# Kernel tuning notes

Hardware: AMD Instinct MI355X
Metric: run time of the kernel (lower is better)

## Reference

```python
"""Hybrid diffusion / flow-matching backbone: DEPTH layers of a parallel-head-group trunk over latent tokens with an un-noised context prefix.

Each layer: adaLN-modulated RMSNorm -> ONE combined input projection whose columns are split among three head groups
(A: FNet 2-D Fourier mixing, 4 channel groups x 64; B: Conformer convolution module, 256 ch; C: 2-D neighbourhood attention,
8 heads x 64) -> concat -> ONE output projection -> gated residual; then adaLN-modulated RMSNorm -> squared-ReLU MLP -> gated residual.
Context tokens use the same weights, are modulated by c_ctx, and read only context tokens; latent NA queries attend in one softmax
to their clamped 2-D grid window plus all context keys.

Inputs:  x (BATCH, SEQ, D_MODEL), c (BATCH, D_MODEL), ctx (BATCH, CTX_LEN, D_MODEL), c_ctx (D_MODEL,), per-layer weights stacked on DEPTH.
Output:  (BATCH, SEQ, D_MODEL) latent stream after the final RMSNorm.
"""
import jax, jax.numpy as jnp
from jax import lax
import numpy as np

D_MODEL = 1024
BATCH = 8
SEQ = 2048
DEPTH = 2

GRID_W = 64
CTX_LEN = 256
D_FOURIER = 256
FOURIER_GROUPS = 4
D_CONV = 256
CONV_WIDTH = 31
N_NA_HEADS = 8
NA_HEAD_DIM = 64
D_NA = N_NA_HEADS * NA_HEAD_DIM
WIN_ROWS = 8
WIN_COLS = 16
QKV_START = D_FOURIER + 2 * D_CONV
KV_START = QKV_START + D_NA
D_IN = QKV_START + 3 * D_NA
D_MIX = D_FOURIER + D_CONV + D_NA
D_FF = 4 * D_MODEL
N_MOD = 6
RMS_EPS = 1e-6
LN_EPS = 1e-5


def rms_norm(x, g):
    xf = x.astype(jnp.float32)
    y = xf * lax.rsqrt(jnp.mean(xf * xf, axis=-1, keepdims=True) + RMS_EPS)
    return (y * g.astype(jnp.float32)).astype(x.dtype)


def layer_norm(x, g, b):
    xf = x.astype(jnp.float32)
    mu = jnp.mean(xf, axis=-1, keepdims=True)
    var = jnp.mean(jnp.square(xf - mu), axis=-1, keepdims=True)
    y = (xf - mu) * lax.rsqrt(var + LN_EPS)
    return (y * g.astype(jnp.float32) + b.astype(jnp.float32)).astype(x.dtype)


def modulate(x, shift, scale):
    return x * (1 + scale) + shift


def split_heads(u):
    b, l, _ = u.shape
    qkv = u[..., QKV_START:].reshape(b, l, 3, N_NA_HEADS, NA_HEAD_DIM)
    return u[..., :D_FOURIER], u[..., D_FOURIER:QKV_START], qkv[:, :, 0], qkv[:, :, 1], qkv[:, :, 2]


def fourier_mix(u, w):
    b, l, _ = u.shape
    ug = u.reshape(b, l, FOURIER_GROUPS, D_FOURIER // FOURIER_GROUPS).astype(jnp.float32)
    f = jnp.fft.fftn(ug, axes=(1, 3), norm="ortho").real
    return f.reshape(b, l, D_FOURIER).astype(u.dtype) @ w


def conv_module(u, dw_w, dw_b, ln_g, ln_b, pw_w, pw_b):
    a, gt = jnp.split(u, 2, axis=-1)
    v = a * jax.nn.sigmoid(gt)
    pad = CONV_WIDTH // 2
    v = lax.conv_general_dilated(v, dw_w[:, None, :].astype(v.dtype), window_strides=(1,), padding=[(pad, pad)],
                                 dimension_numbers=("NWC", "WIO", "NWC"), feature_group_count=D_CONV) + dw_b
    v = jax.nn.silu(layer_norm(v, ln_g, ln_b))
    return v @ pw_w + pw_b


def context_attention(q, k, v):
    s = jnp.einsum("bqhd,bkhd->bhqk", q, k).astype(jnp.float32) * (NA_HEAD_DIM ** -0.5)
    p = jax.nn.softmax(s, axis=-1).astype(v.dtype)
    o = jnp.einsum("bhqk,bkhd->bqhd", p, v)
    return o.reshape(q.shape[0], q.shape[1], D_NA)


def neighbourhood_attention(q, k, v, k_ctx, v_ctx, rpb):
    b, l, h, dh = q.shape
    rows = l // GRID_W
    kr = min(WIN_ROWS, rows)
    r = np.arange(rows)
    row_start = np.clip(r - kr // 2, 0, rows - kr)
    key_rows = row_start[:, None] + np.arange(kr)[None, :]
    col = np.arange(GRID_W)
    col_start = np.clip(col - WIN_COLS // 2, 0, GRID_W - WIN_COLS)
    col_valid = (col[None, :] >= col_start[:, None]) & (col[None, :] < col_start[:, None] + WIN_COLS)
    row_off = key_rows - r[:, None] + (WIN_ROWS - 1)
    col_off = np.clip(col[None, :] - col[:, None] + (WIN_COLS - 1), 0, 2 * WIN_COLS - 2)
    bias = rpb[:, row_off[:, :, None, None], col_off[None, None]].astype(jnp.float32)
    bias = jnp.where(jnp.asarray(col_valid)[None, None, None], bias, -jnp.inf)
    bias = bias.transpose(0, 1, 3, 2, 4).reshape(h, rows, GRID_W, kr * GRID_W)
    qg = q.reshape(b, rows, GRID_W, h, dh)
    kg = k.reshape(b, rows, GRID_W, h, dh)[:, key_rows].reshape(b, rows, kr * GRID_W, h, dh)
    vg = v.reshape(b, rows, GRID_W, h, dh)[:, key_rows].reshape(b, rows, kr * GRID_W, h, dh)
    scale = NA_HEAD_DIM ** -0.5
    s_loc = jnp.einsum("brqhd,brkhd->bhrqk", qg, kg).astype(jnp.float32) * scale + bias[None]
    s_ctx = jnp.einsum("brqhd,bchd->bhrqc", qg, k_ctx).astype(jnp.float32) * scale
    p = jax.nn.softmax(jnp.concatenate([s_loc, s_ctx], axis=-1), axis=-1).astype(v.dtype)
    n_loc = kr * GRID_W
    o = (jnp.einsum("bhrqk,brkhd->brqhd", p[..., :n_loc], vg)
         + jnp.einsum("bhrqc,bchd->brqhd", p[..., n_loc:], v_ctx))
    return o.reshape(b, l, D_NA)


def setup_inputs(seed: int = 0) -> dict:
    key = jax.random.key(seed)
    ks = jax.random.split(key, 24)

    def nrm(k, shape, scale):
        return jax.random.normal(k, shape, jnp.float32) * scale

    return {
        "x": nrm(ks[0], (BATCH, SEQ, D_MODEL), 1.0),
        "c": nrm(ks[1], (BATCH, D_MODEL), 1.0),
        "ctx": nrm(ks[2], (BATCH, CTX_LEN, D_MODEL), 1.0),
        "c_ctx": nrm(ks[3], (D_MODEL,), 1.0),
        "ada_w": nrm(ks[4], (DEPTH, D_MODEL, N_MOD * D_MODEL), D_MODEL ** -0.5),
        "ada_b": nrm(ks[5], (DEPTH, N_MOD * D_MODEL), 0.02),
        "norm1_g": 1.0 + nrm(ks[6], (DEPTH, D_MODEL), 0.05),
        "norm2_g": 1.0 + nrm(ks[7], (DEPTH, D_MODEL), 0.05),
        "w_in": nrm(ks[8], (DEPTH, D_MODEL, D_IN), D_MODEL ** -0.5),
        "w_fourier": nrm(ks[9], (DEPTH, D_FOURIER, D_FOURIER), D_FOURIER ** -0.5),
        "conv_dw_w": nrm(ks[10], (DEPTH, CONV_WIDTH, D_CONV), CONV_WIDTH ** -0.5),
        "conv_dw_b": nrm(ks[11], (DEPTH, D_CONV), 0.02),
        "conv_norm_g": 1.0 + nrm(ks[12], (DEPTH, D_CONV), 0.05),
        "conv_norm_b": nrm(ks[13], (DEPTH, D_CONV), 0.02),
        "conv_pw_w": nrm(ks[14], (DEPTH, D_CONV, D_CONV), D_CONV ** -0.5),
        "conv_pw_b": nrm(ks[15], (DEPTH, D_CONV), 0.02),
        "na_rpb": nrm(ks[16], (DEPTH, N_NA_HEADS, 2 * WIN_ROWS - 1, 2 * WIN_COLS - 1), 0.1),
        "w_out": nrm(ks[17], (DEPTH, D_MIX, D_MODEL), D_MIX ** -0.5),
        "mlp_w1": nrm(ks[18], (DEPTH, D_MODEL, D_FF), D_MODEL ** -0.5),
        "mlp_w2": nrm(ks[19], (DEPTH, D_FF, D_MODEL), D_FF ** -0.5),
        "final_norm_g": 1.0 + nrm(ks[20], (D_MODEL,), 0.05),
    }


def reference(x, c, ctx, c_ctx, ada_w, ada_b, norm1_g, norm2_g, w_in, w_fourier, conv_dw_w, conv_dw_b,
              conv_norm_g, conv_norm_b, conv_pw_w, conv_pw_b, na_rpb, w_out, mlp_w1, mlp_w2, final_norm_g):
    h_lat, h_ctx = x, ctx
    b = x.shape[0]
    n_ctx = ctx.shape[1]
    for i in range(DEPTH):
        last = i == DEPTH - 1
        conv_p = (conv_dw_w[i], conv_dw_b[i], conv_norm_g[i], conv_norm_b[i], conv_pw_w[i], conv_pw_b[i])
        mod = (jax.nn.silu(c) @ ada_w[i] + ada_b[i])[:, None, :]
        sh1, sc1, g1, sh2, sc2, g2 = jnp.split(mod, N_MOD, axis=-1)
        n_ctx_mod = (2 if last else N_MOD) * D_MODEL
        mod_c = (jax.nn.silu(c_ctx) @ ada_w[i][:, :n_ctx_mod] + ada_b[i][:n_ctx_mod])[None, None, :]
        mods_c = jnp.split(mod_c, n_ctx_mod // D_MODEL, axis=-1)

        hn_ctx = modulate(rms_norm(h_ctx, norm1_g[i]), mods_c[0], mods_c[1])
        if last:
            kv = (hn_ctx @ w_in[i][:, KV_START:]).reshape(b, n_ctx, 2, N_NA_HEADS, NA_HEAD_DIM)
            k_ctx, v_ctx = kv[:, :, 0], kv[:, :, 1]
        else:
            uf_c, uc_c, q_ctx, k_ctx, v_ctx = split_heads(hn_ctx @ w_in[i])
            mix_ctx = jnp.concatenate([fourier_mix(uf_c, w_fourier[i]), conv_module(uc_c, *conv_p),
                                       context_attention(q_ctx, k_ctx, v_ctx)], axis=-1)

        hn_lat = modulate(rms_norm(h_lat, norm1_g[i]), sh1, sc1)
        uf, uc, q, k, v = split_heads(hn_lat @ w_in[i])
        mix_lat = jnp.concatenate([fourier_mix(uf, w_fourier[i]), conv_module(uc, *conv_p),
                                   neighbourhood_attention(q, k, v, k_ctx, v_ctx, na_rpb[i])], axis=-1)
        h_lat = h_lat + g1 * (mix_lat @ w_out[i])

        hn = modulate(rms_norm(h_lat, norm2_g[i]), sh2, sc2)
        h_lat = h_lat + g2 * (jnp.square(jax.nn.relu(hn @ mlp_w1[i])) @ mlp_w2[i])

        if not last:
            h_ctx = h_ctx + mods_c[2] * (mix_ctx @ w_out[i])
            hn_c2 = modulate(rms_norm(h_ctx, norm2_g[i]), mods_c[3], mods_c[4])
            h_ctx = h_ctx + mods_c[5] * (jnp.square(jax.nn.relu(hn_c2 @ mlp_w1[i])) @ mlp_w2[i])
    return rms_norm(h_lat, final_norm_g)
```

## Files before the change

kernel.hip:

```cpp
#include <hip/hip_runtime.h>
#include <hip/hip_cooperative_groups.h>
#include <cstdio>
#include <cstdint>
namespace cg = cooperative_groups;
namespace pg8 {
#define PG8_LAS __attribute__((address_space(3)))
typedef unsigned short bf16_t;
typedef short bf16x8 __attribute__((ext_vector_type(8)));
typedef float f32x4 __attribute__((ext_vector_type(4)));
typedef unsigned u32x4 __attribute__((ext_vector_type(4)));
constexpr int BM = 256, BK = 64, HALF = 128, HTB = HALF * BK * 2  , STAGE_BYTES = 8 * HTB, NXCD = 8, WGM = 8;

__host__ __device__ __forceinline__ int lds_byte(int r, int c) { const int st = (r >> 4) * 2 + (c >> 5), rr = r & 15, cc = c & 31, ob = rr * 64 + cc * 2; return st * 1024 + (ob ^ (((ob >> 9) & 1) << 5)); }
__host__ __device__ __forceinline__ void stage_rc(int b, int& R, int& C) { const int st = b / 1024, sb = b % 1024, swz = sb ^ (((sb >> 9) & 1) << 5); R = (st >> 1) * 16 + swz / 64; C = (st & 1) * 32 + (swz % 64) / 2; }
__host__ __device__ __forceinline__ int perm32(int rho) { const int n = rho >> 4, i = rho & 15; return 8 * (i >> 2) + 4 * n + (i & 3); }

struct Unit { int pm, pn, ko; };
struct Gemm { const bf16_t* A; const bf16_t* Bt; int M, N, K; };

struct StaticOrder {
    int nM, nN, nwg, G, c;
    __host__ __device__ void init(int M, int N, int G_, int c_) { nM = M / BM; nN = N / BM; nwg = nM * nN; G = G_; c = c_; }
    __host__ __device__ bool next(int i, Unit& u) const {
        const long L = (long)i * G + c; if (L >= nwg) return false;
// ... 268 lines not shown
            return;
        }
        if (mode == M_RES1 || mode == M_RES2) {
            const bool first = (mode == M_RES1 && layer == 0);
            const int row0 = u.pm * 256; const bool lat = row0 < TL; const int r2 = lat ? row0 : row0 - TL, midx = lat ? (row0 >> 11) : 8;
            const gfloat* srcb = lat ? (first ? p.in(0) : (const gfloat*)p.out()) : (first ? p.in(2) : (const gfloat*)(ws + WS_HCTX));
            gfloat* dstb = lat ? p.out() : (gfloat*)(ws + WS_HCTX);
            const gchar* s = (const gchar*)(srcb + (size_t)r2 * D + u.pn * 256);
            gchar* d = (gchar*)(dstb + (size_t)r2 * D + u.pn * 256);
            const gfloat* gp = (const gfloat*)(ws + WS_MODS) + (size_t)layer * 9 * 6144 + (mode == M_RES1 ? 2 : 5) * D + midx * 6144 + u.pn * 256 + wc * 32 + 8 * fq;
            const unsigned loff = (unsigned)((wr * 64 + fr) * D + wc * 32 + 8 * fq) * 4u;
            f32x4 gv[2][2];
#pragma unroll
            for (int bj = 0; bj < 2; ++bj)
#pragma unroll
                for (int n = 0; n < 2; ++n) gv[bj][n] = *(const GAS f32x4*)(gp + bj * 128 + 4 * n);
#pragma unroll
            for (int ai = 0; ai < 2; ++ai)
#pragma unroll
                for (int m = 0; m < 4; ++m) { const size_t ro = (size_t)((ai * 128 + m * 16) * D) * 4u;
#pragma unroll
                    for (int bj = 0; bj < 2; ++bj) {
                        const f32x4 x0 = *(const GAS f32x4*)(s + ro + bj * 512 + loff), x1 = *(const GAS f32x4*)(s + ro + bj * 512 + 16 + loff);
                        *(GAS f32x4*)(d + ro + bj * 512 + loff) = x0 + gv[bj][0] * acc[ai][bj][m][0];
                        *(GAS f32x4*)(d + ro + bj * 512 + 16 + loff) = x1 + gv[bj][1] * acc[ai][bj][m][1]; } }
            return;
        }
        gbf16* base; int ld; const gfloat* bias = nullptr;
        if (mode == M_URM) {
            if (u.pn >= 4) { store_kfrag(acc, (gbf16*)(ws + WS_KT) + (size_t)(u.pm * 64 + (u.pn - 4) * 4) * 2048, wr, wc, fr, fq); return; }
            ld = URM; base = (gbf16*)(ws + WS_URM) + (size_t)(u.pm * 256) * URM + u.pn * 256; }
        else if (mode == M_HID) { ld = DFF; base = (gbf16*)(ws + WS_HID) + (size_t)(u.pm * 256) * DFF + u.pn * 256; }
        else if (mode == M_SWAP) {
            if (u.pm != 0) { store_vfrag(acc, (gbf16*)(ws + WS_VT) + (size_t)(u.pn * 64 + (u.pm - 7) * 4) * 2048, wr, wc, fr, fq); return; }
            const int tok0 = u.pn * 256; const bool lat = tok0 < TL;
            const int bb = lat ? (tok0 >> 11) : ((tok0 - TL) >> 8), l0 = lat ? (tok0 & (SEQ - 1)) : 0; ld = lat ? SEQ : CTX;
            base = (gbf16*)(ws + (lat ? WS_UTL : WS_UTC)) + (size_t)(bb * 256) * ld + l0;
        } else if (mode == M_DFTL || mode == M_DFTC) {
            const int L = mode == M_DFTL ? SEQ : CTX, lshift = mode == M_DFTL ? 11 : 8, rowbase = mode == M_DFTL ? 0 : TL;
            const int row0 = u.pm * 256, cs = row0 >> lshift, lp0 = row0 & (L - 1);
            ld = 512; base = (gbf16*)(ws + WS_G12) + (size_t)(rowbase + u.pn * L + lp0) * 512 + cs * 256;
        } else {
            ld = D; base = (gbf16*)(ws + WS_MIX) + (size_t)(u.pm * 256) * D + (mode == M_MIXC ? 256 : 0);
            if (mode == M_MIXC) bias = p.in(15) + layer * 256;
        }
        if (mode == M_HID) store_tile_bf16<1>(acc, base, ld, nullptr, wr, wc, fr, fq);
        else store_tile_bf16<0>(acc, base, ld, bias, wr, wc, fr, fq);
    }
};
DI void run_gemm(LAS unsigned char* lds, const gbf16* A, const gbf16* Bt, int K, int Kext, const Sched& S, int mode, int layer, PP p, const int tid) {
    pg8::Gemm g{(const bf16*)A, (const bf16*)Bt, Kext, 0, K}; UEpi e{mode, layer, p};
    pg8::gemm_phase<UEpi, Sched, true, true>(lds, g, S, e, tid);
}
#define XB_TMO      128
#define XB_XCNT(j)  (256  + 64 * (j))
#define XB_XSUB(j)  (1280 + 64 * (j))
#define XB_XGEN(j)  (2304 + 64 * (j))
#define XB_TOP      3328
#define XB_TOPGEN   3392
#define XCD_BAR_WORDS 3456
#define XB_SPIN_CAP (1u << 18)

__device__ __forceinline__ unsigned xb_ld(unsigned* p)              { return __hip_atomic_load(p, __ATOMIC_RELAXED, __HIP_MEMORY_SCOPE_AGENT); }
__device__ __forceinline__ unsigned xb_add(unsigned* p, unsigned v) { return __hip_atomic_fetch_add(p, v, __ATOMIC_RELAXED, __HIP_MEMORY_SCOPE_AGENT); }
__device__ __forceinline__ unsigned xb_xcc_id() { return (unsigned)__builtin_amdgcn_s_getreg((3 << 11) | 20) & 0xFu; }
#define XB_SPIN(cond, bar) do { unsigned _sp = 0; while (cond) { __builtin_amdgcn_s_sleep(1); \
    if ((++_sp & 255u) == 0u) { if (xb_ld(&(bar)[XB_TMO])) break; if (_sp > XB_SPIN_CAP) { atomicAdd(&(bar)[XB_TMO], 1u); break; } } } } while (0)

struct XcdBarrier {
    unsigned* bar; unsigned x;
    volatile LAS unsigned* st;
};

__device__ __forceinline__ XcdBarrier xcd_barrier_post(unsigned* bar, volatile LAS unsigned* st) {
    XcdBarrier b; b.bar = bar; b.x = xb_xcc_id(); b.st = st;
    if (threadIdx.x == 0) (void)xb_add(&bar[XB_XCNT(b.x)], 1u);
    return b;
}
__device__ __forceinline__ void xcd_barrier_complete(unsigned* bar, unsigned x, unsigned& nloc, unsigned& nx) {
    const unsigned G = gridDim.x * gridDim.y * gridDim.z;
    unsigned sum, cnt, mine, sp = 0u;
    for (;;) {
        sum = 0u; cnt = 0u; mine = 0u;
#pragma unroll
        for (unsigned j = 0; j < 16; ++j) { const unsigned c = xb_ld(&bar[XB_XCNT(j)]); sum += c; cnt += (c > 0u) ? 1u : 0u; mine = (j == x) ? c : mine; }
        if (sum == G) break;
        __builtin_amdgcn_s_sleep(1);
        if ((++sp & 255u) == 0u) { if (xb_ld(&bar[XB_TMO])) break; if (sp > XB_SPIN_CAP) { atomicAdd(&bar[XB_TMO], 1u); break; } }
    }
    nloc = mine > 0u ? mine : 1u; nx = cnt > 0u ? cnt : 1u;
}

__device__ __forceinline__ void xcd_barrier(const XcdBarrier& b) {
    asm volatile("s_waitcnt vmcnt(0)" ::: "memory");
    __syncthreads();
    if (threadIdx.x == 0) {
        unsigned* bar = b.bar;
        __builtin_amdgcn_s_waitcnt(0);
        unsigned nloc = b.st[0], nx = b.st[1];
        if (nloc == 0u) { xcd_barrier_complete(bar, b.x, nloc, nx); b.st[0] = nloc; b.st[1] = nx; }
        const unsigned old = xb_add(&bar[XB_XSUB(b.x)], 1u);
        const unsigned gen = old / nloc;
        if (old + 1u == (gen + 1u) * nloc) {
            __builtin_amdgcn_fence(__ATOMIC_RELEASE, "agent");
            asm volatile("s_waitcnt vmcnt(0)" ::: "memory");
            const unsigned og = xb_add(&bar[XB_TOP], 1u);
            const unsigned tg = og / nx;
            if (og + 1u == (tg + 1u) * nx) xb_add(&bar[XB_TOPGEN], 1u);
            else XB_SPIN(xb_ld(&bar[XB_TOPGEN]) == tg, bar);
            __builtin_amdgcn_fence(__ATOMIC_ACQUIRE, "agent");
            xb_add(&bar[XB_XGEN(b.x)], 1u);
            asm volatile("s_waitcnt vmcnt(0)" ::: "memory");
        } else {
            XB_SPIN(xb_ld(&bar[XB_XGEN(b.x)]) == gen, bar);
            __builtin_amdgcn_fence(__ATOMIC_ACQUIRE, "agent");
            asm volatile("s_waitcnt vmcnt(0)" ::: "memory");
        }
    }
    __syncthreads();
}

DI void phase_mods(const PP p, LAS unsigned char* lds, const int tid_, const int bid_) {
    const int tid = tid_, lane = tid & 63, wave = tid >> 6;
    LAS float* s = (LAS float*)lds;
    LAS float* red = (LAS float*)(lds + 36864);
    gfloat* mods = (gfloat*)(p.ws() + WS_MODS);
    for (int i = tid; i < 9 * 1024; i += 512) { const int j = i >> 10, k = i & 1023; const float v = j < 8 ? p.in(1)[j * 1024 + k] : p.in(3)[k]; s[i] = v / (1.f + expf(-v)); }
    __syncthreads();
    for (int item = bid_; item < 192; item += gridDim.x) {
        const int layer = item / 96, cgp = item % 96, col = cgp * 64 + lane;
        const gfloat* W = p.in(4) + (size_t)layer * 1024 * 6144 + col;
        float acc[9];
#pragma unroll
        for (int j = 0; j < 9; ++j) acc[j] = 0.f;
        const int k0 = wave * 128;
#pragma unroll 32
        for (int k = k0; k < k0 + 128; ++k) { const float w = W[(size_t)k * 6144];
#pragma unroll
            for (int j = 0; j < 9; ++j) acc[j] += s[j * 1024 + k] * w; }
#pragma unroll
        for (int j = 0; j < 9; ++j) red[(wave * 9 + j) * 64 + lane] = acc[j];
        __syncthreads();
        for (int t = tid; t < 576; t += 512) { const int j = t >> 6, l = t & 63; float v = p.in(5)[layer * 6144 + cgp * 64 + l];
#pragma unroll
            for (int w = 0; w < 8; ++w) v += red[(w * 9 + j) * 64 + l];
            mods[(size_t)(layer * 9 + j) * 6144 + cgp * 64 + l] = v; }
        __syncthreads();
    }
}
DI void make_tables(const PP p, const int tid_, const int bid_) {
    gbf16* DL = (gbf16*)(p.ws() + WS_DFTL); gbf16* DC = (gbf16*)(p.ws() + WS_DFTC);
    const int gt = bid_ * 512 + tid_, NT = gridDim.x * 512;
    for (int i = gt; i < 4096 * 256; i += NT) { const int row = i >> 8, l0 = (i & 255) * 8, cs = row >> 11, lp = row & 2047;
        float v[8];
#pragma unroll
        for (int e = 0; e < 8; ++e) { const int ph = (lp * (l0 + e)) & 2047; const float x = (float)ph * (1.f / 1024.f); v[e] = (cs ? sinpif(x) : cospif(x)) * 0.022097086912079608f; }
        u32x4 w; w.x = pk2(v[0], v[1]); w.y = pk2(v[2], v[3]); w.z = pk2(v[4], v[5]); w.w = pk2(v[6], v[7]);
        *(GAS u32x4*)(DL + (size_t)row * 2048 + l0) = w; }
    for (int i = gt; i < 512 * 32; i += NT) { const int row = i >> 5, l0 = (i & 31) * 8, cs = row >> 8, lp = row & 255;
        float v[8];
#pragma unroll
        for (int e = 0; e < 8; ++e) { const int ph = (lp * (l0 + e)) & 255; const float x = (float)ph * (1.f / 128.f); v[e] = (cs ? sinpif(x) : cospif(x)) * 0.0625f; }
        u32x4 w; w.x = pk2(v[0], v[1]); w.y = pk2(v[2], v[3]); w.z = pk2(v[4], v[5]); w.w = pk2(v[6], v[7]);
        *(GAS u32x4*)(DC + (size_t)row * 256 + l0) = w; }
}
DI void transpose_item(const gfloat* W, int K, int N, gbf16* WT, LAS float* scr, int item, int lane) {
    const int nblk = N / 32, kb = item / nblk, nb = item % nblk, k0 = 64 * kb, n0 = 32 * nb;
#pragma unroll 8
    for (int i = 0; i < 32; ++i) { const int kk = 2 * i + (lane >> 5); scr[kk * 33 + (lane & 31)] = W[(size_t)(k0 + kk) * N + n0 + (lane & 31)]; }
    LDS_WAIT(); asm volatile("" ::: "memory");
    const int c = lane & 7;
#pragma unroll
    for (int j = 0; j < 4; ++j) { const int n = (lane >> 3) + 8 * j; const LAS float* sp = scr + (8 * c) * 33 + n;
        u32x4 o; o.x = pk2(sp[0 * 33], sp[1 * 33]); o.y = pk2(sp[2 * 33], sp[3 * 33]); o.z = pk2(sp[4 * 33], sp[5 * 33]); o.w = pk2(sp[6 * 33], sp[7 * 33]);
        *(GAS u32x4*)(WT + (size_t)(n0 + n) * K + k0 + 8 * c) = o; }
    LDS_WAIT(); asm volatile("" ::: "memory");
}
DI void conv_weights(const PP p, int layer, LAS unsigned char* lds, const int tid_, const int bid_) {
    const int lane = tid_ & 63, wave = tid_ >> 6;
    LAS float* scr = (LAS float*)(lds + 57344 + wave * 8448);
    const int gw = bid_ * 8 + wave, NGW = gridDim.x * 8;
    const gfloat* Win = p.in(8) + (size_t)layer * D * DIN; const gfloat* Wout = p.in(17) + (size_t)layer * D * D;
    const gfloat* W1 = p.in(18) + (size_t)layer * D * DFF; const gfloat* W2 = p.in(19) + (size_t)layer * DFF * D; const gfloat* Wpw = p.in(14) + (size_t)layer * 256 * 256;
    gbf16* WinT = (gbf16*)(p.ws() + WS_WIN); gbf16* WoutT = (gbf16*)(p.ws() + WS_WOUT); gbf16* W1T = (gbf16*)(p.ws() + WS_W1); gbf16* W2T = (gbf16*)(p.ws() + WS_W2); gbf16* WpwT = (gbf16*)(p.ws() + WS_WPW);
    constexpr int I_IN = 16 * 72, I_OUT = 16 * 32, I_1 = 16 * 128, I_2 = 64 * 32, I_PW = 4 * 8, NIT = I_IN + I_OUT + I_1 + I_2 + I_PW;
    for (int it = gw; it < NIT; it += NGW) {
        int r = it;
        if (r < I_IN) { transpose_item(Win, D, DIN, WinT, scr, r, lane); continue; } r -= I_IN;
        if (r < I_OUT) { transpose_item(Wout, D, D, WoutT, scr, r, lane); continue; } r -= I_OUT;
        if (r < I_1) { transpose_item(W1, D, DFF, W1T, scr, r, lane); continue; } r -= I_1;
        if (r < I_2) { transpose_item(W2, DFF, D, W2T, scr, r, lane); continue; } r -= I_2;
        transpose_item(Wpw, 256, 256, WpwT, scr, r, lane);
    }
    const gfloat* Wf = p.in(9) + (size_t)layer * 256 * 256; gbf16* Wf2t = (gbf16*)(p.ws() + WS_WF2);
    for (int o = bid_ * 512 + tid_; o < 256 * 512; o += gridDim.x * 512) {
        const int n = o >> 9, k = o & 511, cs = k >> 8, g = (k >> 6) & 3, j = k & 63;
        float acc = 0.f;
        for (int jp = 0; jp < 64; ++jp) { const float x = (float)((j * jp) & 63) * (1.f / 32.f); const float t = cs ? sinpif(x) : cospif(x); acc += t * Wf[(size_t)(g * 64 + jp) * 256 + n]; }
        acc *= cs ? -0.125f : 0.125f;
        Wf2t[(size_t)n * 512 + k] = (bf16)(pk2(acc, 0.f) & 0xffffu);
    }
}
DI void phase_norm(const PP p, int layer, int which, int nrows, const int tid_, const int bid_) {
    const int lane = tid_ & 63, wave = tid_ >> 6;
    const int gw = bid_ * 8 + wave, NGW = gridDim.x * 8;
    const bool first = (layer == 0 && which == 0);
    const gfloat* hl = first ? p.in(0) : p.out(); const gfloat* hc = first ? p.in(2) : (const gfloat*)(p.ws() + WS_HCTX);
    const gfloat* g = p.in(which ? 7 : 6) + layer * D;
    const gfloat* mods = (const gfloat*)(p.ws() + WS_MODS) + (size_t)layer * 9 * 6144 + (which ? 3 : 0) * D;
    gbf16* hn = (gbf16*)(p.ws() + WS_HN);
    for (int row = gw; row < nrows; row += NGW) {
        const gfloat* src = row < TL ? hl + (size_t)row * D : hc + (size_t)(row - TL) * D;
        const int midx = row < TL ? (row >> 11) : 8;
        f32x4 v[4]; float ss = 0.f;
#pragma unroll
        for (int jj = 0; jj < 4; ++jj) v[jj] = *(const GAS f32x4*)(src + 4 * (lane + 64 * jj));
        if (!first && row >= TL) {
            const gfloat* sd = (const gfloat*)(p.ws() + WS_SIDE) + (size_t)(row - TL) * D; gfloat* hw = (gfloat*)(p.ws() + WS_HCTX) + (size_t)(row - TL) * D;
#pragma unroll
            for (int jj = 0; jj < 4; ++jj) { const int k = 4 * (lane + 64 * jj);
                v[jj] += (*(const GAS f32x4*)(sd + k) + *(const GAS f32x4*)(sd + 2 * 1024 * 1024 + k)) + *(const GAS f32x4*)(sd + 4 * 1024 * 1024 + k);
                *(GAS f32x4*)(hw + k) = v[jj]; } }
#pragma unroll
        for (int jj = 0; jj < 4; ++jj) ss += (v[jj].x * v[jj].x + v[jj].y * v[jj].y) + (v[jj].z * v[jj].z + v[jj].w * v[jj].w);
        const float rinv = 1.f / sqrtf(wave_sum(ss) * (1.f / D) + 1e-6f);
#pragma unroll
        for (int jj = 0; jj < 4; ++jj) { const int k = 4 * (lane + 64 * jj);
            const f32x4 gg = *(const GAS f32x4*)(g + k), sh = *(const GAS f32x4*)(mods + midx * 6144 + k), sc = *(const GAS f32x4*)(mods + midx * 6144 + D + k);
            const f32x4 y = (v[jj] * rinv * gg) * (sc + 1.f) + sh;
            u32x2 w; w.x = pk2(y.x, y.y); w.y = pk2(y.z, y.w);
            *(GAS u32x2*)(hn + (size_t)row * D + k) = w; }
    }
}
DI void phase_final(const PP p, const int tid_, const int bid_) {
    const int lane = tid_ & 63, wave = tid_ >> 6;
    const int gw = bid_ * 8 + wave, NGW = gridDim.x * 8;
    const gfloat* g = p.in(20);
    for (int row = gw; row < TL; row += NGW) {
        gfloat* src = p.out() + (size_t)row * D;
        f32x4 v[4]; float ss = 0.f;
#pragma unroll
        for (int jj = 0; jj < 4; ++jj) { v[jj] = *(const GAS f32x4*)(src + 4 * (lane + 64 * jj)); ss += (v[jj].x * v[jj].x + v[jj].y * v[jj].y) + (v[jj].z * v[jj].z + v[jj].w * v[jj].w); }
        const float rinv = 1.f / sqrtf(wave_sum(ss) * (1.f / D) + 1e-6f);
#pragma unroll
        for (int jj = 0; jj < 4; ++jj) { const int k = 4 * (lane + 64 * jj); const f32x4 gg = *(const GAS f32x4*)(g + k); *(GAS f32x4*)(src + k) = v[jj] * rinv * gg; }
    }
}
DI void conv_tile(const PP p, int layer, int seqbase, int L, int t0, LAS unsigned char* lds, const int tid_, const int bid_) {
    int tid = tid_; asm volatile("" : "+v"(tid));
    const int lane = tid & 63;
    LAS float* vt = (LAS float*)lds;
    LAS float* red1 = (LAS float*)(lds + 98304);
    LAS float* red2 = (LAS float*)(lds + 98304 + 1024);
    const gbf16* Urm = (const gbf16*)(p.ws() + WS_URM);
    gbf16* cva = (gbf16*)(p.ws() + WS_CVA);
    __syncthreads();
    for (int idx = tid; idx < 94 * 32; idx += 512) { const int tt = idx >> 5, c8 = (idx & 31) * 8, pos = t0 - 15 + tt;
        float v[8];
        if (pos >= 0 && pos < L) { const gbf16* rp = Urm + (size_t)(seqbase + pos) * URM + c8; const bf16x8 a8 = *(const GAS bf16x8*)rp, g8 = *(const GAS bf16x8*)(rp + 256);
#pragma unroll
            for (int e = 0; e < 8; ++e) { const float a = bf2f(a8[e]), gt = bf2f(g8[e]); v[e] = a / (1.f + __expf(-gt)); } }
        else {
#pragma unroll
            for (int e = 0; e < 8; ++e) v[e] = 0.f; }
        *(LAS f32x4*)(vt + tt * 256 + c8) = (f32x4){v[0], v[1], v[2], v[3]}; *(LAS f32x4*)(vt + tt * 256 + c8 + 4) = (f32x4){v[4], v[5], v[6], v[7]}; }
    __syncthreads();
    const int c = tid & 255, th = tid >> 8, wq = (tid >> 6) & 3;
    const gfloat* dw = p.in(10) + (size_t)layer * 31 * 256 + c;
    float w[31];
#pragma unroll
    for (int tap = 0; tap < 31; ++tap) w[tap] = dw[tap * 256];
    const float bias = p.in(11)[layer * 256 + c], lg = p.in(12)[layer * 256 + c], lb = p.in(13)[layer * 256 + c];
    for (int ch = 0; ch < 4; ++ch) {
        const int tb = th * 32 + ch * 8;
        float o[8];
#pragma unroll
        for (int e = 0; e < 8; ++e) { float acc = bias;
#pragma unroll
            for (int tap = 0; tap < 31; ++tap) acc += w[tap] * vt[(tb + e + tap) * 256 + c];
            o[e] = acc; }
#pragma unroll
        for (int e = 0; e < 8; ++e) { const float s1 = wave_sum(o[e]); if (lane == 0) red1[(tb + e) * 4 + wq] = s1; }
        __syncthreads();
#pragma unroll
        for (int e = 0; e < 8; ++e) { const LAS float* r = red1 + (tb + e) * 4; const float mean = ((r[0] + r[1]) + (r[2] + r[3])) * (1.f / 256.f); o[e] -= mean;
            const float s2 = wave_sum(o[e] * o[e]); if (lane == 0) red2[(tb + e) * 4 + wq] = s2; }
        __syncthreads();
#pragma unroll
        for (int e = 0; e < 8; ++e) { const LAS float* r = red2 + (tb + e) * 4; const float var = ((r[0] + r[1]) + (r[2] + r[3])) * (1.f / 256.f);
            const float y = o[e] / sqrtf(var + 1e-5f) * lg + lb; const float z = y / (1.f + __expf(-y));
            cva[(size_t)(seqbase + t0 + tb + e) * 256 + c] = (bf16)(pk2(z, 0.f) & 0xffffu); }
    }
}
#define MFMA32(a, b, c) __builtin_amdgcn_mfma_f32_32x32x16_bf16((a), (b), (c), 0, 0, 0)
DI void attn_load(const gchar* KtB, const gchar* VtB, int tile, int b, int h, int rs, int lane, bf16x8 (&kf)[4], bf16x8 (&vf)[2][2]) {
    const int tileg = tile >= 8 ? (b * 64 + rs * 2 + (tile - 8)) : (TL / 32 + b * 8 + tile);
    const unsigned off = (unsigned)((tileg * 8 + h) * 2048 + lane * 8) * 2u;
#pragma unroll
    for (int ks = 0; ks < 4; ++ks) kf[ks] = *(const GAS bf16x8*)(KtB + off + ks * 1024);
#pragma unroll
    for (int dt = 0; dt < 2; ++dt)
#pragma unroll
        for (int t = 0; t < 2; ++t) vf[dt][t] = *(const GAS bf16x8*)(VtB + off + (dt * 2 + t) * 1024);
}
template <int MODE, int KT> DI void attn_compute(const bf16x8 (&kf)[4], const bf16x8 (&vf)[2][2], const LAS bf16x8* ql_, f32x16 (&o)[2][2], float (&m)[2], float (&ls)[2],
                                                 const LAS float* bl, int kr, int ql, int half) {
    const float SCL = 0.125f * 1.4426950408889634f, NINF = -__builtin_inff();
#pragma unroll
    for (int qt = 0; qt < 2; ++qt) {
        constexpr int dummy = 0; (void)dummy;
        const int VLO = (MODE == 1 && qt != KT) ? (qt == 0 ? 0 : 12) : 0, VHI = (MODE == 1 && qt != KT) ? (qt == 0 ? 4 : 16) : 16;
        f32x16 sv;
#pragma unroll
        for (int v = 0; v < 16; ++v) sv[v] = 0.f;
#pragma unroll
        for (int ks = 0; ks < 4; ++ks) sv = MFMA32(kf[ks], ql_[(qt * 4 + ks) * 64], sv);
        float mx = NINF;
        if (MODE == 1) {
            const int qc = qt * 32 + ql, cs = min(max(qc - 8, 0), 48);
            const int kc0 = KT * 32 + 4 * half;
            const int d0 = kc0 - cs;
            const volatile LAS float* bp = (const volatile LAS float*)bl + (kr * 31 + kc0 - qc + 15 + 48);
            float bias[16];
#pragma unroll
            for (int v = 0; v < 16; ++v) if (v >= VLO && v < VHI) bias[v] = bp[(v & 3) + 8 * (v >> 2)];
#pragma unroll
            for (int v = 0; v < 16; ++v) if (v >= VLO && v < VHI) { const int dv = (v & 3) + 8 * (v >> 2); const bool valid = (unsigned)(d0 + dv) < 16u;
                const float x = valid ? sv[v] * SCL + bias[v] : NINF; sv[v] = x; mx = fmaxf(mx, x); }
        } else {
#pragma unroll
            for (int v = 0; v < 16; ++v) { const float x = sv[v] * SCL; sv[v] = x; mx = fmaxf(mx, x); }
        }
        mx = fmaxf(mx, __shfl_xor(mx, 32));
        const float mn = fmaxf(m[qt], mx), alpha = __builtin_amdgcn_exp2f(m[qt] - mn);
        const bool grew = mn > m[qt]; m[qt] = mn;
        float sum = 0.f;
#pragma unroll
        for (int v = 0; v < 16; ++v) if (v >= VLO && v < VHI) { const float pv = __builtin_amdgcn_exp2f(sv[v] - mn); sv[v] = pv; sum += pv; }
        ls[qt] = ls[qt] * alpha + sum;
        if (__builtin_amdgcn_ballot_w64(grew) != 0ull) {
#pragma unroll
            for (int dt = 0; dt < 2; ++dt)
#pragma unroll
                for (int v = 0; v < 16; ++v) o[dt][qt][v] *= alpha;
        }
#pragma unroll
        for (int t = 0; t < 2; ++t) {
            if (8 * t + 8 <= VLO || 8 * t >= VHI) continue;
            u32x4 pw;
            pw.x = (8 * t + 0 >= VLO && 8 * t + 0 < VHI) ? pk2(sv[8 * t + 0], sv[8 * t + 1]) : 0u; pw.y = (8 * t + 2 >= VLO && 8 * t + 2 < VHI) ? pk2(sv[8 * t + 2], sv[8 * t + 3]) : 0u;
            pw.z = (8 * t + 4 >= VLO && 8 * t + 4 < VHI) ? pk2(sv[8 * t + 4], sv[8 * t + 5]) : 0u; pw.w = (8 * t + 6 >= VLO && 8 * t + 6 < VHI) ? pk2(sv[8 * t + 6], sv[8 * t + 7]) : 0u;
            const bf16x8 pf = __builtin_bit_cast(bf16x8, pw);
#pragma unroll
            for (int dt = 0; dt < 2; ++dt) o[dt][qt] = MFMA32(vf[dt][t], pf, o[dt][qt]); }
    }
}
DI void attn_item(const PP p, int layer, int b, int qbase, int nloc, int r, LAS unsigned char* lds, const int tid_, const int bid_) {
    int tid = tid_; asm volatile("" : "+v"(tid));
    const int lane = tid & 63, h = __builtin_amdgcn_readfirstlane(tid >> 6), ql = lane & 31, half = lane >> 5;
    const gchar* UrmB = (const gchar*)(p.ws() + WS_URM); const gchar* KtB = (const gchar*)(p.ws() + WS_KT); const gchar* VtB = (const gchar*)(p.ws() + WS_VT);
    LAS float* bl = (LAS float*)(lds + h * 9728);
    LAS bf16x8* qlds = (LAS bf16x8*)(lds + h * 9728 + 1536) + lane;
    const int rs = min(max(r - 4, 0), 24);
    const float LOG2E = 1.4426950408889634f, NINF = -__builtin_inff();
    __syncthreads();
    if (nloc) { const gfloat* rp = p.in(16) + (size_t)(layer * 8 + h) * 465;
        for (int i = lane; i < 248; i += 64) { const int kr = i / 31, co = i - kr * 31; bl[48 + i] = rp[(rs - r + 7 + kr) * 31 + co] * LOG2E; } }
    __syncthreads();
#pragma unroll
    for (int qt = 0; qt < 2; ++qt) { const unsigned qoff = (unsigned)((qbase + qt * 32 + ql) * URM + 512 + h * 64 + 32 * half) * 2u;
#pragma unroll
        for (int ks = 0; ks < 4; ++ks) qlds[(qt * 4 + ks) * 64] = *(const GAS bf16x8*)(UrmB + qoff + 16 * ks); }
    f32x16 o[2][2];
#pragma unroll
    for (int a = 0; a < 2; ++a)
#pragma unroll
        for (int c = 0; c < 2; ++c)
#pragma unroll
            for (int v = 0; v < 16; ++v) o[a][c][v] = 0.f;
    float m[2] = {NINF, NINF}, ls[2] = {0.f, 0.f};
    const int ntiles = 8 + nloc;
    bf16x8 kf[4], vf[2][2], kn[4], vn[2][2];
#define ATT_ROT() do { _Pragma("unroll") for (int ks = 0; ks < 4; ++ks) kf[ks] = kn[ks]; _Pragma("unroll") for (int dt = 0; dt < 2; ++dt) _Pragma("unroll") for (int t = 0; t < 2; ++t) vf[dt][t] = vn[dt][t]; } while (0)
    attn_load(KtB, VtB, 0, b, h, rs, lane, kf, vf);
#pragma unroll 1
    for (int tile = 0; tile < 8; ++tile) {
        asm volatile("" ::: "memory");
        attn_load(KtB, VtB, tile + 1 < ntiles ? tile + 1 : tile, b, h, rs, lane, kn, vn);
        attn_compute<0, 0>(kf, vf, qlds, o, m, ls, bl, 0, ql, half);
        ATT_ROT();
    }
#pragma unroll 1
    for (int kr = 0; kr < (nloc >> 1); ++kr) {
        asm volatile("" ::: "memory");
        attn_load(KtB, VtB, 9 + 2 * kr, b, h, rs, lane, kn, vn);
        attn_compute<1, 0>(kf, vf, qlds, o, m, ls, bl, kr, ql, half);
        ATT_ROT();
        asm volatile("" ::: "memory");
        attn_load(KtB, VtB, 10 + 2 * kr < ntiles ? 10 + 2 * kr : 9 + 2 * kr, b, h, rs, lane, kn, vn);
        attn_compute<1, 1>(kf, vf, qlds, o, m, ls, bl, kr, ql, half);
        ATT_ROT();
    }
#undef ATT_ROT
    int tid2 = tid_; asm volatile("" : "+v"(tid2));
    const int ql2 = tid2 & 31, half2 = (tid2 >> 5) & 1; gbf16* mixo = (gbf16*)(p.ws() + WS_MIX);
#pragma unroll
    for (int qt = 0; qt < 2; ++qt) { const float lt_ = ls[qt] + __shfl_xor(ls[qt], 32); const float inv = 1.f / lt_; const int token = qbase + qt * 32 + ql2;
#pragma unroll
        for (int dt = 0; dt < 2; ++dt)
#pragma unroll
            for (int i = 0; i < 4; ++i) { const int d = dt * 32 + 8 * i + 4 * half2; u32x2 w; w.x = pk2(o[dt][qt][4 * i] * inv, o[dt][qt][4 * i + 1] * inv); w.y = pk2(o[dt][qt][4 * i + 2] * inv, o[dt][qt][4 * i + 3] * inv);
                *(GAS u32x2*)((gchar*)mixo + (unsigned)(token * D + 512 + h * 64 + d) * 2u) = w; } }
}
DI void run_phase(const PP p, int ph, LAS unsigned char* lds, const int tid, const int c, const int skip = 0) {
    const int G = gridDim.x;
    if (ph == 0) { phase_mods(p, lds, tid, c); make_tables(p, tid, c); conv_weights(p, 0, lds, tid, c); return; }
    if (ph == NPH - 1) { phase_final(p, tid, c); return; }
    const int layer = (ph - 1) >> 3, sub = (ph - 1) & 7;
    const int M = layer == 0 ? TA : TL;
    if (sub == 0) { if (layer == 1) conv_weights(p, 1, lds, tid, c); phase_norm(p, layer, 0, TA, tid, c); return; }
    if (sub == 5) { phase_norm(p, layer, 1, M, tid, c); return; }
    const int H = G / 2 > 0 ? G / 2 : 1;
#pragma unroll 1
    for (int j = 0; j < 2; ++j) {
        unsigned char* ws = p.ws();
        const gbf16* A = nullptr; const gbf16* Bt = nullptr; int K = 0, nM = 0, nN = 0, cc = c, pmadd = 0, mode = 0, pmbase = 0, ksplit = 1; bool valid = true;
        if (sub == 1) {
            if (j == 0) { A = (const gbf16*)(ws + WS_HN); Bt = (const gbf16*)(ws + WS_WIN) + (size_t)256 * D; K = D; nM = TA / 256; nN = 6; mode = M_URM; }
            else { A = (const gbf16*)(ws + WS_WIN); Bt = (const gbf16*)(ws + WS_HN); K = D; nM = 3; nN = TA / 256; cc = (c + (G - (432 % G))) % G; pmadd = 6; mode = M_SWAP; }
        } else if (sub == 2) {
            if (j == 0) { A = (const gbf16*)(ws + WS_DFTL); Bt = (const gbf16*)(ws + WS_UTL); K = SEQ; nM = 16; nN = 8; mode = M_DFTL; }
            else { A = (const gbf16*)(ws + WS_DFTC); Bt = (const gbf16*)(ws + WS_UTC); K = CTX; nM = 2; nN = 8; cc = (c + H) % G; mode = M_DFTC; valid = (layer == 0); }
        } else if (sub == 3) {
            if (j == 0) { A = (const gbf16*)(ws + WS_G12); Bt = (const gbf16*)(ws + WS_WF2); K = 512; nM = M / 256; nN = 1; mode = M_MIXF; }
            else { A = (const gbf16*)(ws + WS_CVA); Bt = (const gbf16*)(ws + WS_WPW); K = 256; nM = M / 256; nN = 1; cc = (c + G - ((M / 256) % G)) % G; mode = M_MIXC; }
        } else if (sub == 4) { A = (const gbf16*)(ws + WS_MIX); Bt = (const gbf16*)(ws + WS_WOUT); K = D; nN = 4;
            if (j == 0) { nM = TL / 256; mode = M_RES1; } else { nM = TC / 256; pmbase = TL / 256; ksplit = 4; mode = M_RES1K; valid = (layer == 0); }
        }
        else if (sub == 6) { A = (const gbf16*)(ws + WS_HN); Bt = (const gbf16*)(ws + WS_W1); K = D; nM = M / 256; nN = 16; mode = M_HID; valid = (j == 0); }
        else { A = (const gbf16*)(ws + WS_HID); Bt = (const gbf16*)(ws + WS_W2); K = DFF; nN = 4;
            if (j == 0) { nM = TL / 256; mode = M_RES2; } else { nM = TC / 256; pmbase = TL / 256; ksplit = 4; mode = M_RES2K; valid = (layer == 0); }
        }
        if (valid && !(skip & 1)) { Sched S; S.init(nM, nN, G, cc); S.pmadd = pmadd; S.pmbase = pmbase; S.ksplit = ksplit; S.kbytes = (K / ksplit) * 2; int tj = tid; asm volatile("" : "+v"(tj)); run_gemm(lds, A, Bt, K, ksplit > 1 ? K / ksplit : 0, S, mode, layer, p, tj); }
    }
    if (sub == 2) {
        const int natt = (skip & 4) ? 0 : (layer == 0 ? 288 : 256), nconv = (skip & 2) ? 0 : (layer == 0 ? 288 : 256);
        unsigned* ctr = (unsigned*)(p.ws() + WS_CTL) + 64 * layer + 16 * (skip != 0);
        LAS int* slot = (LAS int*)(lds + LDSP_OFF + 512);
#pragma unroll 1
        for (;;) {
            __syncthreads();
            if (tid == 0) *slot = (int)__hip_atomic_fetch_add(ctr, 1u, __ATOMIC_RELAXED, __HIP_MEMORY_SCOPE_AGENT);
            __syncthreads();
            const int it = __builtin_amdgcn_readfirstlane(*slot);
            if (it >= natt + nconv) break;
            if (it < natt) {
                if (it < 256) attn_item(p, layer, it >> 5, (it >> 5) * SEQ + (it & 31) * 64, 16, it & 31, lds, tid, c);
                else { const int i2 = it - 256; attn_item(p, layer, i2 >> 2, TL + (i2 >> 2) * CTX + (i2 & 3) * 64, 0, 0, lds, tid, c); }
            } else {
                const int ic = it - natt; const bool lat = ic < 256; const int i2 = ic - 256;
                conv_tile(p, layer, lat ? (ic >> 5) * SEQ : TL + (i2 >> 2) * CTX, lat ? SEQ : CTX, lat ? (ic & 31) * 64 : (i2 & 3) * 64, lds, tid, c);
            }
        }
    }
}

__global__ void __launch_bounds__(512, 2) fwd_kernel(Params prm) {
    extern __shared__ __attribute__((aligned(16))) unsigned char lds_raw[];
    LAS unsigned char* lds = (LAS unsigned char*)lds_raw;
    {
        const unsigned long long* ka = (const unsigned long long*)__builtin_amdgcn_kernarg_segment_ptr();
        if (threadIdx.x < 23) ((LAS unsigned long long*)(lds + LDSP_OFF))[threadIdx.x] = ka[threadIdx.x];
    }
    __syncthreads();
    PP p; p.P = (const LAS unsigned long long*)(lds + LDSP_OFF);
    if (threadIdx.x < 2) ((LAS unsigned*)(lds + LDSP_OFF + 1024))[threadIdx.x] = 0u;
    __syncthreads();
    const XcdBarrier xbar = xcd_barrier_post((unsigned*)(prm.ws + WS_CTL) + 4096, (volatile LAS unsigned*)(lds + LDSP_OFF + 1024));
    const int lo = prm.ph_lo, hi = prm.ph_hi;
    const int wave_s = __builtin_amdgcn_readfirstlane((int)threadIdx.x >> 6);
#pragma unroll 1
    for (int ph = lo; ph < hi; ++ph) {
        if (ph > lo) { if (hi < 0) cg::this_grid().sync(); else xcd_barrier(xbar); }
        int lane_; asm volatile("v_mbcnt_lo_u32_b32 %0, -1, 0\n\tv_mbcnt_hi_u32_b32 %0, -1, %0" : "=v"(lane_));
        int tid = wave_s * 64 + lane_, bid = blockIdx.x;
        asm volatile("" : "+s"(bid));
        run_phase(p, ph, lds, tid, bid);
        __syncthreads();
#ifdef PROBE_REPEAT
        if ((PROBE_REPEAT >> ph) & 1) { xcd_barrier(xbar); run_phase(p, ph, lds, tid, bid, PROBE_SKIP); __syncthreads(); }
#endif
    }
}

extern "C" void kernel_launch(void* const* d_in, const int* in_sizes, int n_in, void* d_out, int out_size, void* d_ws, size_t ws_size, hipStream_t stream) {
    static int grid = 0;
    if (grid == 0) {
        if (n_in != 21 || ws_size < WS_SIDE + 24 * MiB) { fprintf(stderr, "kernel_launch: unexpected n_in %d / ws_size %zu\n", n_in, ws_size); grid = -1; return; }
        int dev = 0, cus = 0, per_cu = 0;
        (void)hipGetDevice(&dev); (void)hipDeviceGetAttribute(&cus, hipDeviceAttributeMultiprocessorCount, dev);
        (void)hipFuncSetAttribute((const void*)fwd_kernel, hipFuncAttributeMaxDynamicSharedMemorySize, LDS_BYTES);
        (void)hipOccupancyMaxActiveBlocksPerMultiprocessor(&per_cu, (const void*)fwd_kernel, 512, LDS_BYTES);
        if (per_cu < 1) { fprintf(stderr, "kernel_launch: occupancy query says %d blocks/CU\n", per_cu); per_cu = 1; }
        (void)hipGetLastError();
        grid = cus > 0 ? cus : 256;
    }
    if (grid < 0) return;
    (void)hipMemsetAsync((char*)d_ws + WS_CTL, 0, 65536, stream);
    Params p{};
    for (int i = 0; i < 21; ++i) p.in[i] = (const float*)d_in[i];
    p.out = (float*)d_out; p.ws = (unsigned char*)d_ws;
#if SINGLE_LAUNCH
    p.ph_lo = 0; p.ph_hi = NPH;
    void* args[] = {&p};
    hipError_t e = hipLaunchCooperativeKernel((const void*)fwd_kernel, dim3(grid), dim3(512), args, LDS_BYTES, stream);
    if (e != hipSuccess) fprintf(stderr, "cooperative launch failed: %s (grid %d)\n", hipGetErrorString(e), grid);
#else
    for (int ph = 0; ph < NPH; ++ph) { p.ph_lo = ph; p.ph_hi = ph + 1; hipLaunchKernelGGL(fwd_kernel, dim3(grid), dim3(512), LDS_BYTES, stream, p); }
#endif
}
```

Measured before the change: 1.460 ms.

## Use sincos rotation for DFT tables, vectorize transposes, keep Q in registers

The DFT table and Fourier-weight setup now compute one sincospif per group and advance later entries with an angle-addition rotation instead of calling sin/cos per element. The weight transpose loads go from scalar to float4 global reads. In the attention kernel, Q fragments stay in registers rather than being re-read from LDS. V is now loaded in the same iteration it is used while only K is prefetched a tile ahead. This cuts transcendental work, load instruction count and LDS traffic, but the V loads are exposed to latency and the rotation recurrence adds small rounding drift to the tables.

```diff
diff --git a/kernel.hip b/kernel.hip
--- a/kernel.hip
+++ b/kernel.hip
@@ -444,22 +444,27 @@
     gbf16* DL = (gbf16*)(p.ws() + WS_DFTL); gbf16* DC = (gbf16*)(p.ws() + WS_DFTC);
     const int gt = bid_ * 512 + tid_, NT = gridDim.x * 512;
     for (int i = gt; i < 4096 * 256; i += NT) { const int row = i >> 8, l0 = (i & 255) * 8, cs = row >> 11, lp = row & 2047;
-        float v[8];
-#pragma unroll
-        for (int e = 0; e < 8; ++e) { const int ph = (lp * (l0 + e)) & 2047; const float x = (float)ph * (1.f / 1024.f); v[e] = (cs ? sinpif(x) : cospif(x)) * 0.022097086912079608f; }
+        float v[8]; float sn, cn, st, ct;
+        sincospif((float)((lp * l0) & 2047) * (1.f / 1024.f), &sn, &cn); sincospif((float)lp * (1.f / 1024.f), &st, &ct);
+#pragma unroll
+        for (int e = 0; e < 8; ++e) { v[e] = (cs ? sn : cn) * 0.022097086912079608f; const float c2 = cn * ct - sn * st, s2 = sn * ct + cn * st; cn = c2; sn = s2; }
         u32x4 w; w.x = pk2(v[0], v[1]); w.y = pk2(v[2], v[3]); w.z = pk2(v[4], v[5]); w.w = pk2(v[6], v[7]);
         *(GAS u32x4*)(DL + (size_t)row * 2048 + l0) = w; }
     for (int i = gt; i < 512 * 32; i += NT) { const int row = i >> 5, l0 = (i & 31) * 8, cs = row >> 8, lp = row & 255;
-        float v[8];
-#pragma unroll
-        for (int e = 0; e < 8; ++e) { const int ph = (lp * (l0 + e)) & 255; const float x = (float)ph * (1.f / 128.f); v[e] = (cs ? sinpif(x) : cospif(x)) * 0.0625f; }
+        float v[8]; float sn, cn, st, ct;
+        sincospif((float)((lp * l0) & 255) * (1.f / 128.f), &sn, &cn); sincospif((float)lp * (1.f / 128.f), &st, &ct);
+#pragma unroll
+        for (int e = 0; e < 8; ++e) { v[e] = (cs ? sn : cn) * 0.0625f; const float c2 = cn * ct - sn * st, s2 = sn * ct + cn * st; cn = c2; sn = s2; }
         u32x4 w; w.x = pk2(v[0], v[1]); w.y = pk2(v[2], v[3]); w.z = pk2(v[4], v[5]); w.w = pk2(v[6], v[7]);
         *(GAS u32x4*)(DC + (size_t)row * 256 + l0) = w; }
 }
 DI void transpose_item(const gfloat* W, int K, int N, gbf16* WT, LAS float* scr, int item, int lane) {
     const int nblk = N / 32, kb = item / nblk, nb = item % nblk, k0 = 64 * kb, n0 = 32 * nb;
-#pragma unroll 8
-    for (int i = 0; i < 32; ++i) { const int kk = 2 * i + (lane >> 5); scr[kk * 33 + (lane & 31)] = W[(size_t)(k0 + kk) * N + n0 + (lane & 31)]; }
+    f32x4 wv[8];
+#pragma unroll
+    for (int i = 0; i < 8; ++i) wv[i] = *(const GAS f32x4*)(W + (size_t)(k0 + 8 * i + (lane >> 3)) * N + n0 + (lane & 7) * 4);
+#pragma unroll
+    for (int i = 0; i < 8; ++i) { LAS float* d = scr + (8 * i + (lane >> 3)) * 33 + (lane & 7) * 4; d[0] = wv[i].x; d[1] = wv[i].y; d[2] = wv[i].z; d[3] = wv[i].w; }
     LDS_WAIT(); asm volatile("" ::: "memory");
     const int c = lane & 7;
 #pragma unroll
@@ -487,8 +492,10 @@
     const gfloat* Wf = p.in(9) + (size_t)layer * 256 * 256; gbf16* Wf2t = (gbf16*)(p.ws() + WS_WF2);
     for (int o = bid_ * 512 + tid_; o < 256 * 512; o += gridDim.x * 512) {
         const int n = o >> 9, k = o & 511, cs = k >> 8, g = (k >> 6) & 3, j = k & 63;
-        float acc = 0.f;
-        for (int jp = 0; jp < 64; ++jp) { const float x = (float)((j * jp) & 63) * (1.f / 32.f); const float t = cs ? sinpif(x) : cospif(x); acc += t * Wf[(size_t)(g * 64 + jp) * 256 + n]; }
+        float acc = 0.f, st, ct, sn = 0.f, cn = 1.f;
+        sincospif((float)j * (1.f / 32.f), &st, &ct);
+#pragma unroll 16
+        for (int jp = 0; jp < 64; ++jp) { acc += (cs ? sn : cn) * Wf[(size_t)(g * 64 + jp) * 256 + n]; const float c2 = cn * ct - sn * st, s2 = sn * ct + cn * st; cn = c2; sn = s2; }
         acc *= cs ? -0.125f : 0.125f;
         Wf2t[(size_t)n * 512 + k] = (bf16)(pk2(acc, 0.f) & 0xffffu);
     }
@@ -585,17 +592,21 @@
     }
 }
 #define MFMA32(a, b, c) __builtin_amdgcn_mfma_f32_32x32x16_bf16((a), (b), (c), 0, 0, 0)
-DI void attn_load(const gchar* KtB, const gchar* VtB, int tile, int b, int h, int rs, int lane, bf16x8 (&kf)[4], bf16x8 (&vf)[2][2]) {
+DI unsigned attn_off(int tile, int b, int h, int rs, int lane) {
     const int tileg = tile >= 8 ? (b * 64 + rs * 2 + (tile - 8)) : (TL / 32 + b * 8 + tile);
-    const unsigned off = (unsigned)((tileg * 8 + h) * 2048 + lane * 8) * 2u;
+    return (unsigned)((tileg * 8 + h) * 2048 + lane * 8) * 2u;
+}
+DI void attn_load_k(const gchar* KtB, unsigned off, bf16x8 (&kf)[4]) {
 #pragma unroll
     for (int ks = 0; ks < 4; ++ks) kf[ks] = *(const GAS bf16x8*)(KtB + off + ks * 1024);
+}
+DI void attn_load_v(const gchar* VtB, unsigned off, bf16x8 (&vf)[2][2]) {
 #pragma unroll
     for (int dt = 0; dt < 2; ++dt)
 #pragma unroll
         for (int t = 0; t < 2; ++t) vf[dt][t] = *(const GAS bf16x8*)(VtB + off + (dt * 2 + t) * 1024);
 }
-template <int MODE, int KT> DI void attn_compute(const bf16x8 (&kf)[4], const bf16x8 (&vf)[2][2], const LAS bf16x8* ql_, f32x16 (&o)[2][2], float (&m)[2], float (&ls)[2],
+template <int MODE, int KT> DI void attn_compute(const bf16x8 (&kf)[4], const bf16x8 (&vf)[2][2], const bf16x8 (&qf)[2][4], f32x16 (&o)[2][2], float (&m)[2], float (&ls)[2],
                                                  const LAS float* bl, int kr, int ql, int half) {
     const float SCL = 0.125f * 1.4426950408889634f, NINF = -__builtin_inff();
 #pragma unroll
@@ -606,7 +617,7 @@
 #pragma unroll
         for (int v = 0; v < 16; ++v) sv[v] = 0.f;
 #pragma unroll
-        for (int ks = 0; ks < 4; ++ks) sv = MFMA32(kf[ks], ql_[(qt * 4 + ks) * 64], sv);
+        for (int ks = 0; ks < 4; ++ks) sv = MFMA32(kf[ks], qf[qt][ks], sv);
         float mx = NINF;
         if (MODE == 1) {
             const int qc = qt * 32 + ql, cs = min(max(qc - 8, 0), 48);
@@ -659,10 +670,11 @@
     if (nloc) { const gfloat* rp = p.in(16) + (size_t)(layer * 8 + h) * 465;
         for (int i = lane; i < 248; i += 64) { const int kr = i / 31, co = i - kr * 31; bl[48 + i] = rp[(rs - r + 7 + kr) * 31 + co] * LOG2E; } }
     __syncthreads();
+    bf16x8 qf[2][4];
 #pragma unroll
     for (int qt = 0; qt < 2; ++qt) { const unsigned qoff = (unsigned)((qbase + qt * 32 + ql) * URM + 512 + h * 64 + 32 * half) * 2u;
 #pragma unroll
-        for (int ks = 0; ks < 4; ++ks) qlds[(qt * 4 + ks) * 64] = *(const GAS bf16x8*)(UrmB + qoff + 16 * ks); }
+        for (int ks = 0; ks < 4; ++ks) qf[qt][ks] = *(const GAS bf16x8*)(UrmB + qoff + 16 * ks); }
     f32x16 o[2][2];
 #pragma unroll
     for (int a = 0; a < 2; ++a)
@@ -672,25 +684,28 @@
             for (int v = 0; v < 16; ++v) o[a][c][v] = 0.f;
     float m[2] = {NINF, NINF}, ls[2] = {0.f, 0.f};
     const int ntiles = 8 + nloc;
-    bf16x8 kf[4], vf[2][2], kn[4], vn[2][2];
-#define ATT_ROT() do { _Pragma("unroll") for (int ks = 0; ks < 4; ++ks) kf[ks] = kn[ks]; _Pragma("unroll") for (int dt = 0; dt < 2; ++dt) _Pragma("unroll") for (int t = 0; t < 2; ++t) vf[dt][t] = vn[dt][t]; } while (0)
-    attn_load(KtB, VtB, 0, b, h, rs, lane, kf, vf);
+    bf16x8 kf[4], vf[2][2], kn[4];
+#define ATT_ROT() do { _Pragma("unroll") for (int ks = 0; ks < 4; ++ks) kf[ks] = kn[ks]; } while (0)
+    attn_load_k(KtB, attn_off(0, b, h, rs, lane), kf);
 #pragma unroll 1
     for (int tile = 0; tile < 8; ++tile) {
         asm volatile("" ::: "memory");
-        attn_load(KtB, VtB, tile + 1 < ntiles ? tile + 1 : tile, b, h, rs, lane, kn, vn);
-        attn_compute<0, 0>(kf, vf, qlds, o, m, ls, bl, 0, ql, half);
+        attn_load_v(VtB, attn_off(tile, b, h, rs, lane), vf);
+        attn_load_k(KtB, attn_off(tile + 1 < ntiles ? tile + 1 : tile, b, h, rs, lane), kn);
+        attn_compute<0, 0>(kf, vf, qf, o, m, ls, bl, 0, ql, half);
         ATT_ROT();
     }
 #pragma unroll 1
     for (int kr = 0; kr < (nloc >> 1); ++kr) {
         asm volatile("" ::: "memory");
-        attn_load(KtB, VtB, 9 + 2 * kr, b, h, rs, lane, kn, vn);
-        attn_compute<1, 0>(kf, vf, qlds, o, m, ls, bl, kr, ql, half);
+        attn_load_v(VtB, attn_off(8 + 2 * kr, b, h, rs, lane), vf);
+        attn_load_k(KtB, attn_off(9 + 2 * kr, b, h, rs, lane), kn);
+        attn_compute<1, 0>(kf, vf, qf, o, m, ls, bl, kr, ql, half);
         ATT_ROT();
         asm volatile("" ::: "memory");
-        attn_load(KtB, VtB, 10 + 2 * kr < ntiles ? 10 + 2 * kr : 9 + 2 * kr, b, h, rs, lane, kn, vn);
-        attn_compute<1, 1>(kf, vf, qlds, o, m, ls, bl, kr, ql, half);
+        attn_load_v(VtB, attn_off(9 + 2 * kr, b, h, rs, lane), vf);
+        attn_load_k(KtB, attn_off(10 + 2 * kr < ntiles ? 10 + 2 * kr : 9 + 2 * kr, b, h, rs, lane), kn);
+        attn_compute<1, 1>(kf, vf, qf, o, m, ls, bl, kr, ql, half);
         ATT_ROT();
     }
 #undef ATT_ROT
```

Result: faster. 1.393 ms (-4.6%).
